# Kernel tuning notes

Measured on AMD Instinct MI355X. Metric: run time of the kernel, lower is better.

Reference implementation:

```python
import jax, jax.numpy as jnp
from jax import lax

D_MODEL = 1024
BATCH = 8
SEQ = 8192
DEPTH = 4
DEC_BATCH = 16
DEC_SEQ = 64

CHUNK = 64
N_MIXERS = 2
N_HGRN_LAYERS = (DEPTH + N_MIXERS - 1) // N_MIXERS
N_GLA_LAYERS = DEPTH // N_MIXERS
HGRN_HEAD_DIM = 128
HGRN_HEADS = D_MODEL // HGRN_HEAD_DIM
HGRN_WIDTH = HGRN_HEADS * HGRN_HEAD_DIM
GLA_HEADS = 4
GLA_KEY_DIM = D_MODEL // (2 * GLA_HEADS)
GLA_VAL_DIM = D_MODEL // GLA_HEADS
GLA_GATE_RANK = 16
GLA_TAU = 16.0
MEM_TOKENS = 256
MEM_HEADS = 4
MEM_HEAD_DIM = 128
MEM_WIDTH = MEM_HEADS * MEM_HEAD_DIM
D_FF = 2816
ALPHA = (2.0 * DEPTH) ** 0.25
BETA = (8.0 * DEPTH) ** -0.25
LN_EPS = 1e-5
RMS_EPS = 1e-6
GATE_CLAMP = 1.0 - 1e-6
HGRN_SPLITS = (HGRN_WIDTH, 2 * HGRN_WIDTH, 3 * HGRN_WIDTH, 4 * HGRN_WIDTH)
HGRN_IN = 4 * HGRN_WIDTH + MEM_WIDTH
HGRN_MIX_WIDTH = HGRN_WIDTH + MEM_WIDTH
GLA_QK = GLA_HEADS * GLA_KEY_DIM
GLA_V = GLA_HEADS * GLA_VAL_DIM
GLA_SPLITS = (GLA_QK, 2 * GLA_QK, 2 * GLA_QK + GLA_V, 2 * GLA_QK + 2 * GLA_V, 2 * GLA_QK + 2 * GLA_V + GLA_GATE_RANK)
GLA_IN = 2 * GLA_QK + 2 * GLA_V + GLA_GATE_RANK + MEM_WIDTH
GLA_MIX_WIDTH = GLA_V + MEM_WIDTH


def layer_norm(x, gain, bias):
    xf = x.astype(jnp.float32)
    mu = jnp.mean(xf, axis=-1, keepdims=True)
    var = jnp.mean(jnp.square(xf - mu), axis=-1, keepdims=True)
    return ((xf - mu) * lax.rsqrt(var + LN_EPS) * gain + bias).astype(x.dtype)


def swiglu(x, w_gate, w_up, w_down):
    return (jax.nn.silu(x @ w_gate) * (x @ w_up)) @ w_down


def gated_linear_attention(q, k, v, log_a, s0):
    B, L, H, K = q.shape
    V = v.shape[-1]
    C = min(CHUNK, L)
    N = L // C
    f32 = jnp.float32

    def chunks(t):
        return t.astype(f32).reshape(B, N, C, H, t.shape[-1]).swapaxes(0, 1)

    causal = jnp.tril(jnp.ones((C, C), dtype=bool))[None, :, :, None, None]

    def step(s, blk):
        qc, kc, vc, gc = blk
        b = jnp.cumsum(gc, axis=1)
        diff = b[:, :, None] - b[:, None]
        decay = jnp.where(causal, jnp.exp(jnp.minimum(diff, 0.0)), 0.0)
        scores = jnp.einsum('bthk,btshk,bshk->bhts', qc, decay, kc)
        o = (jnp.einsum('bhts,bshv->bthv', scores, vc)
             + jnp.einsum('bthk,bhkv->bthv', qc * jnp.exp(b), s))
        b_last = b[:, -1]
        s = (jnp.exp(b_last)[..., None] * s
             + jnp.einsum('bshk,bshv->bhkv', kc * jnp.exp(b_last[:, None] - b), vc))
        return s, o

    s_final, o = lax.scan(step, s0.astype(f32), (chunks(q), chunks(k), chunks(v), chunks(log_a)))
    return o.swapaxes(0, 1).reshape(B, L, H, V), s_final.astype(s0.dtype)


def head_rmsnorm_gate(o, gain, gate, dtype):
    B, L, H, V = o.shape
    o = o * lax.rsqrt(jnp.mean(o * o, axis=-1, keepdims=True) + RMS_EPS)
    return (o.reshape(B, L, H * V) * gain * jax.nn.silu(gate.astype(jnp.float32))).astype(dtype)


def hgrn2_mixer(x, w_in, lower_bound, norm_gain, s0):
    B, L, _ = x.shape
    q, f, i, g, xq = jnp.split(x @ w_in, HGRN_SPLITS, axis=-1)
    heads = lambda t: t.reshape(B, L, HGRN_HEADS, HGRN_HEAD_DIM)
    f32 = f.astype(jnp.float32)
    k = (1.0 - lower_bound) * jax.nn.sigmoid(-f32)
    log_f = jnp.log1p(-jnp.minimum(k, GATE_CLAMP))
    q = jax.nn.silu(q) * HGRN_HEAD_DIM ** -0.5
    o, s = gated_linear_attention(heads(q), heads(k), heads(i), heads(log_f), s0)
    return head_rmsnorm_gate(o, norm_gain, g, x.dtype), xq, s


def gla_mixer(x, w_in, w_gate2, b_gate, norm_gain, s0):
    B, L, _ = x.shape
    q, k, v, r, ga, xq = jnp.split(x @ w_in, GLA_SPLITS, axis=-1)
    heads_k = lambda t: t.reshape(B, L, GLA_HEADS, GLA_KEY_DIM)
    log_a = jax.nn.log_sigmoid((ga @ w_gate2 + b_gate).astype(jnp.float32)) / GLA_TAU
    o, s = gated_linear_attention(heads_k(q) * GLA_KEY_DIM ** -0.5, heads_k(k),
                                  v.reshape(B, L, GLA_HEADS, GLA_VAL_DIM), heads_k(log_a), s0)
    return head_rmsnorm_gate(o, norm_gain, r, x.dtype), xq, s


def memory_attention(xq, mem_k, mem_v):
    B, L, _ = xq.shape
    q = xq.reshape(B, L, MEM_HEADS, MEM_HEAD_DIM)
    s = jnp.einsum('blhd,bmhd->bhlm', q, mem_k).astype(jnp.float32) * MEM_HEAD_DIM ** -0.5
    p = jax.nn.softmax(s, axis=-1).astype(mem_v.dtype)
    return jnp.einsum('bhlm,bmhd->blhd', p, mem_v).reshape(B, L, MEM_WIDTH)


def run_trunk(x, mem_k, mem_v, s_hgrn, s_gla, ffn_w_gate, ffn_w_up, ffn_w_down, ln_gain, ln_bias,
              hgrn_w_in, hgrn_lb_logits, hgrn_norm, hgrn_w_out,
              gla_w_in, gla_w_gate2, gla_b_gate, gla_norm, gla_w_out):
    sm = jax.nn.softmax(hgrn_lb_logits.astype(jnp.float32), axis=0)
    lower_bounds = jnp.cumsum(sm, axis=0) - sm[0]
    new_h, new_g = [], []
    for layer in range(DEPTH):
        x = layer_norm(ALPHA * x + 0.5 * swiglu(x, ffn_w_gate[layer, 0], ffn_w_up[layer, 0], ffn_w_down[layer, 0]),
                       ln_gain[layer, 0], ln_bias[layer, 0])
        j = layer // N_MIXERS
        if layer % N_MIXERS == 0:
            mix, xq, s = hgrn2_mixer(x, hgrn_w_in[j], lower_bounds[j], hgrn_norm[j], s_hgrn[j])
            w_out = hgrn_w_out[j]
            new_h.append(s)
        else:
            mix, xq, s = gla_mixer(x, gla_w_in[j], gla_w_gate2[j], gla_b_gate[j], gla_norm[j], s_gla[j])
            w_out = gla_w_out[j]
            new_g.append(s)
        xo = memory_attention(xq, mem_k[layer], mem_v[layer])
        x = layer_norm(ALPHA * x + jnp.concatenate([mix, xo], axis=-1) @ w_out,
                       ln_gain[layer, 1], ln_bias[layer, 1])
        x = layer_norm(ALPHA * x + 0.5 * swiglu(x, ffn_w_gate[layer, 1], ffn_w_up[layer, 1], ffn_w_down[layer, 1]),
                       ln_gain[layer, 2], ln_bias[layer, 2])
    return x, jnp.stack(new_h), jnp.stack(new_g)


def setup_inputs(seed: int = 0) -> dict:
    key = jax.random.key(seed)
    ks = jax.random.split(key, 26)
    nrm = lambda k, shape, scale: jax.random.normal(k, shape, jnp.float32) * scale
    d = D_MODEL
    hgrn_col_scale = jnp.concatenate([jnp.ones((2 * HGRN_WIDTH,)), BETA * jnp.ones((HGRN_WIDTH,)),
                                      jnp.ones((HGRN_WIDTH + MEM_WIDTH,))])
    gla_col_scale = jnp.concatenate([jnp.ones((2 * GLA_QK,)), BETA * jnp.ones((GLA_V,)),
                                     jnp.ones((GLA_V + GLA_GATE_RANK + MEM_WIDTH,))])
    return {
        'x_prompt': nrm(ks[0], (BATCH, SEQ, d), 1.0),
        'x_sample': nrm(ks[1], (DEC_BATCH, DEC_SEQ, d), 1.0),
        'mem_prompt': nrm(ks[2], (BATCH, MEM_TOKENS, d), 1.0),
        'cache_mem_k': nrm(ks[3], (DEPTH, DEC_BATCH, MEM_TOKENS, MEM_HEADS, MEM_HEAD_DIM), 1.0),
        'cache_mem_v': nrm(ks[4], (DEPTH, DEC_BATCH, MEM_TOKENS, MEM_HEADS, MEM_HEAD_DIM), BETA),
        'state_hgrn': nrm(ks[5], (N_HGRN_LAYERS, DEC_BATCH, HGRN_HEADS, HGRN_HEAD_DIM, HGRN_HEAD_DIM), 0.5),
        'state_gla': nrm(ks[6], (N_GLA_LAYERS, DEC_BATCH, GLA_HEADS, GLA_KEY_DIM, GLA_VAL_DIM), 1.0),
        'ffn_w_gate': nrm(ks[7], (DEPTH, 2, d, D_FF), d ** -0.5),
        'ffn_w_up': nrm(ks[8], (DEPTH, 2, d, D_FF), d ** -0.5),
        'ffn_w_down': nrm(ks[9], (DEPTH, 2, D_FF, d), BETA * D_FF ** -0.5),
        'ln_gain': 1.0 + nrm(ks[10], (DEPTH, 3, d), 0.02),
        'ln_bias': nrm(ks[11], (DEPTH, 3, d), 0.02),
        'hgrn_w_in': nrm(ks[12], (N_HGRN_LAYERS, d, HGRN_IN), d ** -0.5) * hgrn_col_scale,
        'hgrn_lb_logits': nrm(ks[13], (N_HGRN_LAYERS, HGRN_WIDTH), 0.5),
        'hgrn_norm': 1.0 + nrm(ks[14], (N_HGRN_LAYERS, HGRN_WIDTH), 0.02),
        'hgrn_w_out': nrm(ks[15], (N_HGRN_LAYERS, HGRN_MIX_WIDTH, d), BETA * HGRN_MIX_WIDTH ** -0.5),
        'gla_w_in': nrm(ks[16], (N_GLA_LAYERS, d, GLA_IN), d ** -0.5) * gla_col_scale,
        'gla_w_gate2': nrm(ks[17], (N_GLA_LAYERS, GLA_GATE_RANK, GLA_QK), GLA_GATE_RANK ** -0.5),
        'gla_b_gate': nrm(ks[18], (N_GLA_LAYERS, GLA_QK), 0.1),
        'gla_norm': 1.0 + nrm(ks[19], (N_GLA_LAYERS, GLA_V), 0.02),
        'gla_w_out': nrm(ks[20], (N_GLA_LAYERS, GLA_MIX_WIDTH, d), BETA * GLA_MIX_WIDTH ** -0.5),
        'mem_w_k': nrm(ks[21], (DEPTH, d, MEM_WIDTH), d ** -0.5),
        'mem_w_v': nrm(ks[22], (DEPTH, d, MEM_WIDTH), BETA * d ** -0.5),
    }


def reference(x_prompt, x_sample, mem_prompt, cache_mem_k, cache_mem_v, state_hgrn, state_gla,
              ffn_w_gate, ffn_w_up, ffn_w_down, ln_gain, ln_bias,
              hgrn_w_in, hgrn_lb_logits, hgrn_norm, hgrn_w_out,
              gla_w_in, gla_w_gate2, gla_b_gate, gla_norm, gla_w_out, mem_w_k, mem_w_v):
    weights = (ffn_w_gate, ffn_w_up, ffn_w_down, ln_gain, ln_bias,
               hgrn_w_in, hgrn_lb_logits, hgrn_norm, hgrn_w_out,
               gla_w_in, gla_w_gate2, gla_b_gate, gla_norm, gla_w_out)
    b = x_prompt.shape[0]
    mem_k_prompt = jnp.einsum('bmd,ldc->lbmc', mem_prompt, mem_w_k).reshape(DEPTH, b, MEM_TOKENS, MEM_HEADS, MEM_HEAD_DIM)
    mem_v_prompt = jnp.einsum('bmd,ldc->lbmc', mem_prompt, mem_w_v).reshape(DEPTH, b, MEM_TOKENS, MEM_HEADS, MEM_HEAD_DIM)
    zeros_h = jnp.zeros((N_HGRN_LAYERS, b, HGRN_HEADS, HGRN_HEAD_DIM, HGRN_HEAD_DIM), x_prompt.dtype)
    zeros_g = jnp.zeros((N_GLA_LAYERS, b, GLA_HEADS, GLA_KEY_DIM, GLA_VAL_DIM), x_prompt.dtype)
    y_prompt, state_hgrn_prompt, state_gla_prompt = run_trunk(
        x_prompt, mem_k_prompt, mem_v_prompt, zeros_h, zeros_g, *weights)
    y_sample, state_hgrn_sample, state_gla_sample = run_trunk(
        x_sample, cache_mem_k, cache_mem_v, state_hgrn, state_gla, *weights)
    return (y_prompt, y_sample, state_hgrn_prompt, state_gla_prompt, mem_k_prompt, mem_v_prompt,
            state_hgrn_sample, state_gla_sample)
```

## Files before the change

kernel.hip:

```cpp
#include <hip/hip_runtime.h>
#include <hip/hip_cooperative_groups.h>
#include <cstdio>
namespace cg = cooperative_groups;

#ifndef ONE_LAUNCH
#define ONE_LAUNCH 1
#endif

#define LAS __attribute__((address_space(3)))
typedef unsigned short bf16_t;
typedef short bf16x8 __attribute__((ext_vector_type(8)));
typedef float f32x4 __attribute__((ext_vector_type(4)));
typedef float f32x2 __attribute__((ext_vector_type(2)));
typedef unsigned u32x4 __attribute__((ext_vector_type(4)));
typedef unsigned u32x2 __attribute__((ext_vector_type(2)));
typedef __bf16 nbf2 __attribute__((ext_vector_type(2)));

constexpr int D = 1024, MP = 65536, MS = 1024, MROWS = MP + MS, FF = 2816;
constexpr int HG_LD = 4608, GL_LD = 4096;
constexpr float ALPHA = 1.6817928305074292f;
constexpr int NTHR = 512;
constexpr int LDS_BYTES = 136 * 1024;
constexpr int LDS_X = 131072;

constexpr size_t O_Y = 0;
constexpr size_t O_SHP = (size_t)MROWS * D;
constexpr size_t O_SGP = O_SHP + 2u * 8 * 8 * 128 * 128;
constexpr size_t O_MK = O_SGP + 2u * 8 * 4 * 128 * 256;
constexpr size_t O_MV = O_MK + 4u * 2048 * 512;
constexpr size_t O_SHS = O_MV + 4u * 2048 * 512;
constexpr size_t O_SGS = O_SHS + 2u * 16 * 8 * 128 * 128;

constexpr size_t WS_WGU = 0;
constexpr size_t WS_WD = WS_WGU + 8ull * 5632 * 1024 * 2;
constexpr size_t WS_HWIN = WS_WD + 8ull * 1024 * 2816 * 2;
constexpr size_t WS_GWIN = WS_HWIN + 2ull * 4608 * 1024 * 2;
constexpr size_t WS_WOUT = WS_GWIN + 2ull * 4096 * 1024 * 2;
constexpr size_t WS_MEMW = WS_WOUT + 4ull * 1024 * 1536 * 2;
constexpr size_t WS_MEMP = WS_MEMW + 4096ull * 1024 * 2;
constexpr size_t WS_MKB = WS_MEMP + 2048ull * 1024 * 2;
constexpr size_t WS_MVB = WS_MKB + 4ull * 2048 * 512 * 2;
constexpr size_t WS_CKB = WS_MVB + 4ull * 2048 * 512 * 2;
constexpr size_t WS_CVB = WS_CKB + 4ull * 4096 * 512 * 2;
constexpr size_t WS_XN = WS_CVB + 4ull * 4096 * 512 * 2;
constexpr size_t WS_PROJ = WS_XN + (size_t)MROWS * 1024 * 2;
constexpr size_t WS_VEC = WS_PROJ + (size_t)MROWS * 4608 * 2;
constexpr size_t WS_BAR = WS_VEC + 3ull * (MROWS / 64) * 1024 * 4;
constexpr size_t WS_STATS = WS_BAR + 16384;
constexpr size_t WS_CV_WGU = WS_STATS + 12ull * MROWS * 8;
constexpr size_t WS_CV_HWIN = WS_CV_WGU + 8ull * 2 * 5632 * 4;
constexpr size_t WS_CV_GWIN = WS_CV_HWIN + 2ull * 2 * 4608 * 4;
constexpr size_t WS_ZERO_END = WS_CV_GWIN + 2ull * 2 * 4096 * 4;
constexpr size_t WS_END = WS_ZERO_END;

struct Params {
// ... 361 lines not shown
    const int lane = tid_ & 63, wv = tid_ >> 6;
    float gn[2][8];
#pragma unroll
    for (int hh = 0; hh < 2; ++hh)
#pragma unroll
        for (int i = 0; i < 8; ++i) gn[hh][i] = gain[hh * 512 + 8 * lane + i];
    const float invn = lanes_per_head == 16 ? (1.0f / 128.0f) : (1.0f / 256.0f);
    for (int row = lbid() * 8 + wv; row < MROWS; row += gridDim.x * 8) {
        bf16_t* pr = proj + (size_t)row * ld;
#pragma unroll
        for (int hh = 0; hh < 2; ++hh) {
            const u32x4 ov = *(const u32x4*)(pr + ocol + hh * 512 + 8 * lane), gv = *(const u32x4*)(pr + gcol + hh * 512 + 8 * lane);
            float o[8], g[8];
#pragma unroll
            for (int i = 0; i < 4; ++i) { o[2 * i] = bflo(ov[i]); o[2 * i + 1] = bfhi(ov[i]); g[2 * i] = bflo(gv[i]); g[2 * i + 1] = bfhi(gv[i]); }
            float s = 0.f;
#pragma unroll
            for (int i = 0; i < 8; ++i) s += o[i] * o[i];
            s += __shfl_xor(s, 1); s += __shfl_xor(s, 2); s += __shfl_xor(s, 4); s += __shfl_xor(s, 8);
            if (lanes_per_head == 32) s += __shfl_xor(s, 16);
            const float rs = 1.0f / sqrtf(s * invn + 1e-6f);
            float r[8];
#pragma unroll
            for (int i = 0; i < 8; ++i) r[i] = o[i] * rs * gn[hh][i] * g[i] * sigmoidf_(g[i]);
            u32x4 w; w.x = pk2(r[0], r[1]); w.y = pk2(r[2], r[3]); w.z = pk2(r[4], r[5]); w.w = pk2(r[6], r[7]);
            *(u32x4*)(pr + ocol + hh * 512 + 8 * lane) = w;
        }
    }
}

constexpr int MP_G = 0, MP_T = 32768, MP_KTT = 34816, MP_END = MP_KTT + 128 * 72 * 2;
static_assert(MP_END <= 131072, "prepass LDS");

struct PrepArgs {
    bf16_t* proj; int ld; size_t row0; int qcol, kcol, gcol; int gla;
    const float* lb0; const float* lb1; int lbj; const float* bgate;
    bf16_t* ktb;
    float* em; float* el; float* elm;
};

__device__ __forceinline__ void mixprep_item(LAS unsigned char* lds, const PrepArgs& a) {
    int tid_ = threadIdx.x; asm volatile("" : "+v"(tid_));
    const int tid = tid_;
    LAS float* G = (LAS float*)(lds + MP_G); LAS float* T = (LAS float*)(lds + MP_T); LAS bf16_t* KTT = (LAS bf16_t*)(lds + MP_KTT);
    const int t0 = tid >> 4, cv = tid & 15, c8 = cv * 8;
    float cA[8], cB[8];
#pragma unroll
    for (int i = 0; i < 8; ++i) {
        if (a.gla) { cA[i] = a.bgate[c8 + i]; cB[i] = 0.f; }
        else { float lb = 0.f; if (a.lbj == 1) lb = sigmoidf_(a.lb1[c8 + i] - a.lb0[c8 + i]); cA[i] = lb; cB[i] = 1.0f - lb; }
    }
    const float qscale = 0.08838834764831845f;
    bf16_t* base = a.proj + a.row0 * a.ld;
    float qv[2][8], kv[2][8];
#pragma unroll
    for (int rr = 0; rr < 2; ++rr) {
        const bf16_t* rp = base + (size_t)(t0 + 32 * rr) * a.ld + c8;
        const u32x4 rq = *(const u32x4*)(rp + a.qcol), rk = *(const u32x4*)(rp + a.kcol);
        u32x4 rg = {0u, 0u, 0u, 0u}; if (a.gla) rg = *(const u32x4*)(rp + a.gcol);
        float gvv[8];
#pragma unroll
        for (int i = 0; i < 8; ++i) {
            const unsigned uq = rq[i >> 1], uk = rk[i >> 1], ug = rg[i >> 1];
            const float q = (i & 1) ? bfhi(uq) : bflo(uq), k = (i & 1) ? bfhi(uk) : bflo(uk);
            if (a.gla) {
                const float g = ((i & 1) ? bfhi(ug) : bflo(ug)) + cA[i];
                qv[rr][i] = q * qscale; kv[rr][i] = k;
                gvv[i] = (fminf(g, 0.f) - __logf(1.0f + __expf(-fabsf(g)))) * (1.0f / 16.0f);
            } else {
                qv[rr][i] = q * sigmoidf_(q) * qscale;
                const float e = __expf(-k), r = 1.0f / (1.0f + e);
                kv[rr][i] = cB[i] * e * r;
                gvv[i] = __logf(fmaxf(cA[i] + cB[i] * r, 1e-6f));
            }
        }
        LAS float* gp = G + (t0 + 32 * rr) * 128 + c8;
        *(LAS f32x4*)gp = (f32x4){gvv[0], gvv[1], gvv[2], gvv[3]}; *(LAS f32x4*)(gp + 4) = (f32x4){gvv[4], gvv[5], gvv[6], gvv[7]};
    }
    __syncthreads();
    { const int k = tid & 127, sg = tid >> 7; float run = 0.f;
#pragma unroll
      for (int i = 0; i < 16; ++i) { run += G[(16 * sg + i) * 128 + k]; G[(16 * sg + i) * 128 + k] = run; }
      T[sg * 128 + k] = run; }
    __syncthreads();
    {
        float tA[8], tB[8], tC[8], bmid[8], blast[8];
        { const f32x4 x0 = *(const LAS f32x4*)(T + c8), x1 = *(const LAS f32x4*)(T + c8 + 4), y0 = *(const LAS f32x4*)(T + 128 + c8), y1 = *(const LAS f32x4*)(T + 128 + c8 + 4),
              z0 = *(const LAS f32x4*)(T + 256 + c8), z1 = *(const LAS f32x4*)(T + 256 + c8 + 4);
          const f32x4 m0 = *(const LAS f32x4*)(G + 31 * 128 + c8), m1 = *(const LAS f32x4*)(G + 31 * 128 + c8 + 4), l0 = *(const LAS f32x4*)(G + 63 * 128 + c8), l1 = *(const LAS f32x4*)(G + 63 * 128 + c8 + 4);
#pragma unroll
          for (int i = 0; i < 4; ++i) { tA[i] = x0[i]; tA[4 + i] = x1[i]; tB[i] = x0[i] + y0[i]; tB[4 + i] = x1[i] + y1[i]; tC[i] = tB[i] + z0[i]; tC[4 + i] = tB[4 + i] + z1[i];
              bmid[i] = m0[i] + tA[i]; bmid[4 + i] = m1[i] + tA[4 + i]; blast[i] = l0[i] + tC[i]; blast[4 + i] = l1[i] + tC[4 + i]; } }
#pragma unroll
        for (int rr = 0; rr < 2; ++rr) {
            const int t = t0 + 32 * rr, sg = t >> 4;
            const f32x4 g0 = *(const LAS f32x4*)(G + t * 128 + c8), g1 = *(const LAS f32x4*)(G + t * 128 + c8 + 4);
            float qt[8], kt[8];
#pragma unroll
            for (int i = 0; i < 8; ++i) {
                const float off = sg == 0 ? 0.f : (sg == 1 ? tA[i] : (sg == 2 ? tB[i] : tC[i]));
                const float b = (i < 4 ? g0[i & 3] : g1[i & 3]) + off;
                qt[i] = qv[rr][i] * __expf(fminf(b - bmid[i], 80.f));
                kt[i] = kv[rr][i] * __expf(fminf(bmid[i] - b, 80.f));
            }
            bf16_t* rp = base + (size_t)t * a.ld + c8;
            u32x4 w;
            w.x = pk2(qt[0], qt[1]); w.y = pk2(qt[2], qt[3]); w.z = pk2(qt[4], qt[5]); w.w = pk2(qt[6], qt[7]); *(u32x4*)(rp + a.qcol) = w;
            w.x = pk2(kt[0], kt[1]); w.y = pk2(kt[2], kt[3]); w.z = pk2(kt[4], kt[5]); w.w = pk2(kt[6], kt[7]); *(u32x4*)(rp + a.kcol) = w;
#pragma unroll
            for (int i = 0; i < 4; ++i) { KTT[(c8 + 2 * i) * 72 + t] = (bf16_t)(w[i] & 0xffffu); KTT[(c8 + 2 * i + 1) * 72 + t] = (bf16_t)(w[i] >> 16); }
        }
        if (t0 == 0) {
            f32x4 v0, v1;
#pragma unroll
            for (int i = 0; i < 4; ++i) { v0[i] = __expf(bmid[i]); v1[i] = __expf(bmid[4 + i]); }
            *(f32x4*)(a.em + c8) = v0; *(f32x4*)(a.em + c8 + 4) = v1;
#pragma unroll
            for (int i = 0; i < 4; ++i) { v0[i] = __expf(blast[i]); v1[i] = __expf(blast[4 + i]); }
            *(f32x4*)(a.el + c8) = v0; *(f32x4*)(a.el + c8 + 4) = v1;
#pragma unroll
            for (int i = 0; i < 4; ++i) { v0[i] = __expf(blast[i] - bmid[i]); v1[i] = __expf(blast[4 + i] - bmid[4 + i]); }
            *(f32x4*)(a.elm + c8) = v0; *(f32x4*)(a.elm + c8 + 4) = v1;
        }
    }
    __syncthreads();
    { const int k = tid >> 2, j = tid & 3;
      const u32x4 w0 = *(const LAS u32x4*)(KTT + k * 72 + 16 * j), w1 = *(const LAS u32x4*)(KTT + k * 72 + 16 * j + 8);
      *(u32x4*)(a.ktb + k * 64 + 16 * j) = w0; *(u32x4*)(a.ktb + k * 64 + 16 * j + 8) = w1; }
    __syncthreads();
}

constexpr int MX_QT = 0, MX_KT = MX_QT + 17408, MX_KTT = MX_KT + 17408, MX_VT = MX_KTT + 18432, MX_PP = MX_VT + 4608, MX_ST = MX_PP + 9216, MX_END = MX_ST + 8704;
static_assert(MX_END <= 131072, "mixer LDS");

struct ChainArgs {
    bf16_t* proj; int ld; size_t row0; int nchunks;
    int qcol, kcol, vcol;
    const bf16_t* ktb;
    size_t ktb_stride;
    const float* em; const float* el; const float* elm; int vec_stride;
    const float* s0; float* sout; int sstride;
};

__device__ __forceinline__ void mixer_chain(LAS unsigned char* lds, const ChainArgs& a) {
    int tid_ = threadIdx.x; asm volatile("" : "+v"(tid_));
    const int tid = tid_, wid = __builtin_amdgcn_readfirstlane(tid >> 6), lane = tid & 63, fr = lane & 15, fq = lane >> 4;
    LAS bf16_t* QT = (LAS bf16_t*)(lds + MX_QT); LAS bf16_t* KT = (LAS bf16_t*)(lds + MX_KT); LAS bf16_t* KTT = (LAS bf16_t*)(lds + MX_KTT);
    LAS bf16_t* VT = (LAS bf16_t*)(lds + MX_VT); LAS bf16_t* PP = (LAS bf16_t*)(lds + MX_PP); LAS bf16_t* ST = (LAS bf16_t*)(lds + MX_ST);
    const int t0 = tid >> 4, c8 = (tid & 15) * 8;
    f32x4 Sacc[2];
#pragma unroll
    for (int vi = 0; vi < 2; ++vi)
#pragma unroll
        for (int j = 0; j < 4; ++j) Sacc[vi][j] = a.s0 ? a.s0[(size_t)(16 * wid + 4 * fq + j) * a.sstride + 16 * vi + fr] : 0.f;
    u32x4 rq[2], rk[2], rkt[2], rv; f32x4 vem, vel, velm;
    rv = (u32x4){0u, 0u, 0u, 0u};
    auto issue_loads = [&](int c) {
        const bf16_t* base = a.proj + (a.row0 + (size_t)c * 64) * a.ld;
#pragma unroll
        for (int rr = 0; rr < 2; ++rr) { const bf16_t* rp = base + (size_t)(t0 + 32 * rr) * a.ld + c8; rq[rr] = *(const u32x4*)(rp + a.qcol); rk[rr] = *(const u32x4*)(rp + a.kcol); }
        const bf16_t* kp = a.ktb + (size_t)c * a.ktb_stride + (tid >> 2) * 64 + 16 * (tid & 3);
// ... 17 lines not shown
        __syncthreads();
        { const int ti = wid >> 1;
#pragma unroll
          for (int sh = 0; sh < 2; ++sh) { const int si = 2 * (wid & 1) + sh; f32x4 pa = {0.f, 0.f, 0.f, 0.f};
              if (si <= ti) {
#pragma unroll
                  for (int kk = 0; kk < 4; ++kk) { const bf16x8 A = *(const LAS bf16x8*)(KT + (16 * si + fr) * 136 + 32 * kk + 8 * fq), B = *(const LAS bf16x8*)(QT + (16 * ti + fr) * 136 + 32 * kk + 8 * fq); pa = MFMA16(A, B, pa); }
                  if (si == ti) {
#pragma unroll
                      for (int j = 0; j < 4; ++j) if (4 * fq + j > fr) pa[j] = 0.f; }
              }
              u32x2 w; w.x = pk2(pa[0], pa[1]); w.y = pk2(pa[2], pa[3]); *(LAS u32x2*)(PP + (16 * ti + fr) * 72 + 16 * si + 4 * fq) = w; } }
        __syncthreads();
        { const int ti = wid >> 1, vi = wid & 1; f32x4 o = {0.f, 0.f, 0.f, 0.f};
#pragma unroll
          for (int kk = 0; kk < 2; ++kk) { const bf16x8 A = *(const LAS bf16x8*)(VT + (16 * vi + fr) * 72 + 32 * kk + 8 * fq), B = *(const LAS bf16x8*)(PP + (16 * ti + fr) * 72 + 32 * kk + 8 * fq); o = MFMA16(A, B, o); }
#pragma unroll
          for (int kk = 0; kk < 4; ++kk) { const bf16x8 A = *(const LAS bf16x8*)(ST + (16 * vi + fr) * 136 + 32 * kk + 8 * fq), B = *(const LAS bf16x8*)(QT + (16 * ti + fr) * 136 + 32 * kk + 8 * fq); o = MFMA16(A, B, o); }
          u32x2 w; w.x = pk2(o[0], o[1]); w.y = pk2(o[2], o[3]);
          *(u32x2*)(a.proj + (a.row0 + (size_t)c * 64 + 16 * ti + fr) * a.ld + a.vcol + 16 * vi + 4 * fq) = w; }
#pragma unroll
        for (int vi = 0; vi < 2; ++vi) { f32x4 u = {0.f, 0.f, 0.f, 0.f};
#pragma unroll
            for (int kk = 0; kk < 2; ++kk) { const bf16x8 A = *(const LAS bf16x8*)(KTT + (16 * wid + fr) * 72 + 32 * kk + 8 * fq), B = *(const LAS bf16x8*)(VT + (16 * vi + fr) * 72 + 32 * kk + 8 * fq); u = MFMA16(A, B, u); }
            Sacc[vi] = Sacc[vi] * cel + u * celm; }
        __syncthreads();
    }
#pragma unroll
    for (int vi = 0; vi < 2; ++vi)
#pragma unroll
        for (int j = 0; j < 4; ++j) a.sout[(size_t)(16 * wid + 4 * fq + j) * a.sstride + 16 * vi + fr] = Sacc[vi][j];
}

constexpr int AT_PITCH = 264;
__device__ __forceinline__ void mem_attn(LAS unsigned char* lds, const bf16_t* Kb, const bf16_t* Vb, bf16_t* Q, int ld, int nrows) {
    int tid_ = threadIdx.x; asm volatile("" : "+v"(tid_));
    const int tid = tid_, wid = __builtin_amdgcn_readfirstlane(tid >> 6), lane = tid & 63, fr = lane & 15, fq = lane >> 4;
    LAS bf16_t* VT = (LAS bf16_t*)lds;
#pragma unroll
    for (int it = 0; it < 8; ++it) { const int idx = tid + NTHR * it, key = idx >> 4, v8 = (idx & 15) * 8; const u32x4 v = *(const u32x4*)(Vb + (size_t)key * 512 + v8);
#pragma unroll
        for (int i = 0; i < 8; ++i) VT[(v8 + i) * AT_PITCH + key] = (bf16_t)((i & 1) ? (v[i >> 1] >> 16) : (v[i >> 1] & 0xffffu)); }
    __syncthreads();
    const float sc = 0.08838834764831845f;
    for (int q0 = wid * 16; q0 < nrows; q0 += 128) {
        bf16x8 Qf0, Qf1, Qf2, Qf3;
        { const bf16_t* qp = Q + (size_t)(q0 + fr) * ld + 8 * fq; Qf0 = *(const bf16x8*)(qp); Qf1 = *(const bf16x8*)(qp + 32); Qf2 = *(const bf16x8*)(qp + 64); Qf3 = *(const bf16x8*)(qp + 96); }
        f32x4 s[16];
#pragma unroll
        for (int a = 0; a < 16; ++a) {
            const bf16_t* kp = Kb + (size_t)(16 * a + fr) * 512 + 8 * fq;
            f32x4 t = {0.f, 0.f, 0.f, 0.f};
            t = MFMA16(*(const bf16x8*)(kp), Qf0, t); t = MFMA16(*(const bf16x8*)(kp + 32), Qf1, t); t = MFMA16(*(const bf16x8*)(kp + 64), Qf2, t); t = MFMA16(*(const bf16x8*)(kp + 96), Qf3, t);
            s[a] = t;
            if ((a & 1) == 1) asm volatile("" ::: "memory");
        }
        float mx = -3.0e38f;
#pragma unroll
        for (int a = 0; a < 16; ++a) mx = fmaxf(fmaxf(mx, fmaxf(s[a][0], s[a][1])), fmaxf(s[a][2], s[a][3]));
        mx = fmaxf(mx, __shfl_xor(mx, 16)); mx = fmaxf(mx, __shfl_xor(mx, 32));
        float sum = 0.f; u32x2 pk[16];
#pragma unroll
        for (int a = 0; a < 16; ++a) { const float e0 = __expf((s[a][0] - mx) * sc), e1 = __expf((s[a][1] - mx) * sc), e2 = __expf((s[a][2] - mx) * sc), e3 = __expf((s[a][3] - mx) * sc);
            sum += (e0 + e1) + (e2 + e3); pk[a].x = pk2(e0, e1); pk[a].y = pk2(e2, e3); }
        sum += __shfl_xor(sum, 16); sum += __shfl_xor(sum, 32);
        const float inv = 1.0f / sum;
        f32x4 o[8];
#pragma unroll
        for (int dt = 0; dt < 8; ++dt) o[dt] = (f32x4){0.f, 0.f, 0.f, 0.f};
#pragma unroll
        for (int ap = 0; ap < 8; ++ap) {
            const u32x4 bv = {pk[2 * ap].x, pk[2 * ap].y, pk[2 * ap + 1].x, pk[2 * ap + 1].y};
            const bf16x8 B = __builtin_bit_cast(bf16x8, bv);
#pragma unroll
            for (int dt = 0; dt < 8; ++dt) {
                const u32x2 lo = *(const LAS u32x2*)(VT + (16 * dt + fr) * AT_PITCH + 32 * ap + 4 * fq), hi = *(const LAS u32x2*)(VT + (16 * dt + fr) * AT_PITCH + 32 * ap + 16 + 4 * fq);
                const u32x4 av = {lo.x, lo.y, hi.x, hi.y};
                o[dt] = MFMA16(__builtin_bit_cast(bf16x8, av), B, o[dt]);
            }
        }
#pragma unroll
        for (int dt = 0; dt < 8; ++dt) { u32x2 w; w.x = pk2(o[dt][0] * inv, o[dt][1] * inv); w.y = pk2(o[dt][2] * inv, o[dt][3] * inv);
            *(u32x2*)(Q + (size_t)(q0 + fr) * ld + 16 * dt + 4 * fq) = w; }
    }
    __syncthreads();
}

constexpr int NCHUNK = MROWS / 64;
__device__ __forceinline__ void mixprep_phase(LAS unsigned char* lds, const Params& p, int layer) {
    const int j = layer >> 1, gla = layer & 1, w = lbid(), G = gridDim.x;
    bf16_t* proj = (bf16_t*)(p.ws + WS_PROJ);
    const int ld = gla ? GL_LD : HG_LD, nh = gla ? 4 : 8;
    bf16_t* ktb = (bf16_t*)(p.ws + WS_XN);
    float* vec = (float*)(p.ws + WS_VEC);
    const int xq = gla ? 3584 : 4096;
    for (int it = w; it < 256 + 64; it += G) {
        const bf16_t* Kb; const bf16_t* Vb; bf16_t* Qp; int nrows;
        if (it < 256) { const int bh = it >> 3, grp = it & 7, b = bh >> 2, h = bh & 3;
            Kb = (const bf16_t*)(p.ws + WS_MKB) + ((size_t)layer * 2048 + b * 256) * 512 + h * 128;
            Vb = (const bf16_t*)(p.ws + WS_MVB) + ((size_t)layer * 2048 + b * 256) * 512 + h * 128;
            Qp = proj + ((size_t)b * 8192 + grp * 1024) * ld + xq + h * 128; nrows = 1024;
        } else { const int bh = it - 256, b = bh >> 2, h = bh & 3;
            Kb = (const bf16_t*)(p.ws + WS_CKB) + ((size_t)layer * 4096 + b * 256) * 512 + h * 128;
            Vb = (const bf16_t*)(p.ws + WS_CVB) + ((size_t)layer * 4096 + b * 256) * 512 + h * 128;
            Qp = proj + ((size_t)MP + b * 64) * ld + xq + h * 128; nrows = 64;
        }
        mem_attn(lds, Kb, Vb, Qp, ld, nrows);
    }
    for (int it = w; it < NCHUNK * nh; it += G) {
        const int ci = it / nh, h = it % nh;
        PrepArgs a;
        a.proj = proj; a.ld = ld; a.row0 = (size_t)ci * 64; a.gla = gla; a.lbj = j;
        if (gla) { a.qcol = h * 128; a.kcol = 512 + h * 128; a.gcol = 1024 + h * 128; a.bgate = p.in[18] + j * 512 + h * 128; a.lb0 = a.lb1 = nullptr; }
        else { a.qcol = h * 128; a.kcol = 1024 + h * 128; a.gcol = 0; a.bgate = nullptr; a.lb0 = p.in[13] + h * 128; a.lb1 = p.in[13] + 1024 + h * 128; }
        a.ktb = ktb + ((size_t)ci * nh + h) * 8192;
        a.em = vec + (size_t)ci * 1024 + h * 128; a.el = a.em + (size_t)NCHUNK * 1024; a.elm = a.el + (size_t)NCHUNK * 1024;
        mixprep_item(lds, a);
    }
}
__device__ __forceinline__ void chain_phase(LAS unsigned char* lds, const Params& p, int layer) {
    const int j = layer >> 1, gla = layer & 1, w = lbid(), G = gridDim.x;
    bf16_t* proj = (bf16_t*)(p.ws + WS_PROJ);
    const int ld = gla ? GL_LD : HG_LD;
    const int nvs = gla ? 8 : 4, nh = gla ? 4 : 8, vdim = gla ? 256 : 128;
    const bf16_t* ktb = (const bf16_t*)(p.ws + WS_XN);
    const float* vec = (const float*)(p.ws + WS_VEC);
    const int n_prompt = 8 * nh * nvs  , n_sample = 16 * nh * nvs  ;
    for (int it = w; it < n_prompt + n_sample; it += G) {
        const bool smp = it >= n_prompt; const int id = smp ? it - n_prompt : it;
        const int lo = id & 7, rest = id >> 3, vs = rest % nvs, hi = rest / nvs, bh = lo + 8 * hi, b = bh / nh, h = bh % nh;
        ChainArgs a;
        a.proj = proj; a.ld = ld;
        a.row0 = smp ? (size_t)MP + (size_t)b * 64 : (size_t)b * 8192; a.nchunks = smp ? 1 : 128;
        const int ci0 = smp ? 1024 + b : b * 128;
        if (gla) { a.qcol = h * 128; a.kcol = 512 + h * 128; a.vcol = 2560 + h * 256 + 32 * vs; }
        else { a.qcol = h * 128; a.kcol = 1024 + h * 128; a.vcol = 3072 + h * 128 + 32 * vs; }
        a.ktb = ktb + ((size_t)ci0 * nh + h) * 8192; a.ktb_stride = (size_t)nh * 8192;
        a.em = vec + (size_t)ci0 * 1024 + h * 128; a.el = a.em + (size_t)NCHUNK * 1024; a.elm = a.el + (size_t)NCHUNK * 1024; a.vec_stride = 1024;
        const size_t per_b = (size_t)nh * 128 * vdim, so = ((size_t)b * nh + h) * 128 * vdim + 32 * vs;
        if (smp) { a.s0 = (gla ? p.in[6] : p.in[5]) + (size_t)j * 16 * per_b + so; a.sout = p.out + (gla ? O_SGS : O_SHS) + (size_t)j * 16 * per_b + so; }
        else { a.s0 = nullptr; a.sout = p.out + (gla ? O_SGP : O_SHP) + (size_t)j * 8 * per_b + so; }
        a.sstride = vdim;
        mixer_chain(lds, a);
    }
}

#define XB_TMO      128
#define XB_XCNT(j)  (256  + 64 * (j))
#define XB_XSUB(j)  (1280 + 64 * (j))
#define XB_XGEN(j)  (2304 + 64 * (j))
#define XB_TOP      3328
// ... 25 lines not shown
    nloc = mine > 0u ? mine : 1u; nx = cnt > 0u ? cnt : 1u;
}
__device__ __forceinline__ void xcd_barrier(const XcdBarrier& b) {
    asm volatile("s_waitcnt vmcnt(0)" ::: "memory");
    __syncthreads();
    if (threadIdx.x == 0) {
        unsigned* bar = b.bar;
        __builtin_amdgcn_s_waitcnt(0);
        unsigned nloc = b.st[0], nx = b.st[1];
        if (nloc == 0u) { xcd_barrier_complete(bar, b.x, nloc, nx); b.st[0] = nloc; b.st[1] = nx; }
        const unsigned old = xb_add(&bar[XB_XSUB(b.x)], 1u);
        const unsigned gen = old / nloc;
        if (old + 1u == (gen + 1u) * nloc) {
            __builtin_amdgcn_fence(__ATOMIC_RELEASE, "agent");
            asm volatile("s_waitcnt vmcnt(0)" ::: "memory");
            const unsigned og = xb_add(&bar[XB_TOP], 1u);
            const unsigned tg = og / nx;
            if (og + 1u == (tg + 1u) * nx) xb_add(&bar[XB_TOPGEN], 1u);
            else XB_SPIN(xb_ld(&bar[XB_TOPGEN]) == tg, bar);
            __builtin_amdgcn_fence(__ATOMIC_ACQUIRE, "agent");
            xb_add(&bar[XB_XGEN(b.x)], 1u);
            asm volatile("s_waitcnt vmcnt(0)" ::: "memory");
        } else {
            XB_SPIN(xb_ld(&bar[XB_XGEN(b.x)]) == gen, bar);
            __builtin_amdgcn_fence(__ATOMIC_ACQUIRE, "agent");
            asm volatile("s_waitcnt vmcnt(0)" ::: "memory");
        }
    }
    __syncthreads();
}

constexpr int PPL = 9;
constexpr int NPHASE = 2 + 4 * PPL + 1;
constexpr int LDS_ST_OFF = 135168;
#define WSB(off) ((bf16_t*)(p.ws + (off)))
#define STATS(li) ((float*)(p.ws + WS_STATS) + (size_t)(li) * MROWS * 2)
__global__ void __launch_bounds__(NTHR, 2) trunk_fwd(Params p) {
    extern __shared__ __attribute__((aligned(16))) unsigned char lds_raw[];
    LAS unsigned char* lds = (LAS unsigned char*)lds_raw;
    if (p.ph_hi - p.ph_lo > 1) {
        if (threadIdx.x < 4) ((LAS unsigned*)(lds + LDS_ST_OFF))[threadIdx.x] = 0u;
        __syncthreads();
        (void)xcd_barrier_post((unsigned*)(p.ws + WS_BAR), (volatile LAS unsigned*)(lds + LDS_ST_OFF));
    }
    for (int ph = p.ph_lo; ph < p.ph_hi; ++ph) {
        if (ph == 0) prep_phase(lds, p);
        else if (ph == 1) { Epi E{EPI_MEMKV, nullptr, 0, nullptr, 0.f, p.out + O_MK, p.out + O_MV, WSB(WS_MKB), WSB(WS_MVB), nullptr, nullptr, nullptr, nullptr, nullptr};
            gemm_phase<EPI_MEMKV>(lds, WSB(WS_MEMP), 1024, WSB(WS_MEMW), 2048, 4096, 1024, E); }
        else if (ph == NPHASE - 1) ln_phase(p.out + O_Y, nullptr, p.in[10] + 11 * 1024, p.in[11] + 11 * 1024);
        else {
            const int layer = (ph - 2) / PPL, s = (ph - 2) % PPL, gla = layer & 1, j = layer >> 1;
            if (s == 0 || s == 7) {
                const int lf = layer * 2 + (s == 7), li = (s == 7) ? 3 * layer + 1 : 3 * layer - 1;
                const float* cv = (const float*)(p.ws + WS_CV_WGU) + (size_t)lf * 2 * 5632;
                Epi E{EPI_SWIGLU, WSB(WS_PROJ), FF, nullptr, 0.f, nullptr, nullptr, nullptr, nullptr, li >= 0 ? STATS(li) : nullptr, cv, cv + 5632, nullptr, nullptr};
                gemm_phase<EPI_SWIGLU>(lds, WSB(WS_XN), 1024, WSB(WS_WGU) + (size_t)lf * 5632 * 1024, MROWS, 5632, 1024, E); }
            else if (s == 1 || s == 8) {
                const int lf = layer * 2 + (s == 8), li_in = (s == 8) ? 3 * layer + 1 : 3 * layer - 1, li_out = (s == 8) ? 3 * layer + 2 : 3 * layer;
                Epi E{EPI_RES, nullptr, 0, p.out + O_Y, 0.5f, nullptr, nullptr, nullptr, nullptr, li_in >= 0 ? STATS(li_in) : nullptr,
                      li_in >= 0 ? p.in[10] + li_in * 1024 : nullptr, li_in >= 0 ? p.in[11] + li_in * 1024 : nullptr, STATS(li_out), WSB(WS_XN)};
                gemm_phase<EPI_RES>(lds, WSB(WS_PROJ), FF, WSB(WS_WD) + (size_t)lf * 1024 * FF, MROWS, 1024, FF, E); }
            else if (s == 2) {
                const int li = 3 * layer;
                const float* cv = gla ? (const float*)(p.ws + WS_CV_GWIN) + (size_t)j * 2 * 4096 : (const float*)(p.ws + WS_CV_HWIN) + (size_t)j * 2 * 4608;
                Epi E{EPI_BF16, WSB(WS_PROJ), gla ? GL_LD : HG_LD, nullptr, 0.f, nullptr, nullptr, nullptr, nullptr, STATS(li), cv, cv + (gla ? 4096 : 4608), nullptr, nullptr};
                if (gla) gemm_phase<EPI_BF16>(lds, WSB(WS_XN), 1024, WSB(WS_GWIN) + (size_t)j * 4096 * 1024, MROWS, 4096, 1024, E);
                else gemm_phase<EPI_BF16>(lds, WSB(WS_XN), 1024, WSB(WS_HWIN) + (size_t)j * 4608 * 1024, MROWS, 4608, 1024, E); }
// ... 48 lines not shown
```

Before: 17.29 ms.

## Prefetch next mixer-prep chunk loads and stage memory-attention keys in LDS

The mixer prepass now assigns one head per block and loops over chunks with a fixed stride, issuing the global loads for the next chunk before the scan and barriers of the current one, so load latency overlaps compute. Memory attention also copies K into LDS alongside the transposed V, so the MFMA score loop reads keys from LDS instead of strided global memory. LDS per block grows from 136 to 144 KB, which may limit occupancy at two blocks per CU. The fixed head-per-block mapping assumes the grid size is a multiple of the head count; otherwise some work could be skipped or uneven.

```diff
diff --git a/kernel.hip b/kernel.hip
--- a/kernel.hip
+++ b/kernel.hip
@@ -20,7 +20,9 @@
 constexpr int HG_LD = 4608, GL_LD = 4096;
 constexpr float ALPHA = 1.6817928305074292f;
 constexpr int NTHR = 512;
-constexpr int LDS_BYTES = 136 * 1024;
+constexpr int LDS_BYTES = 144 * 1024;
+constexpr int LDS_ST_OFF = 143360;
+constexpr int NCHUNK = MROWS / 64;
 constexpr int LDS_X = 131072;
 
 constexpr size_t O_Y = 0;
@@ -448,14 +450,8 @@
 constexpr int MP_G = 0, MP_T = 32768, MP_KTT = 34816, MP_END = MP_KTT + 128 * 72 * 2;
 static_assert(MP_END <= 131072, "prepass LDS");
 
-struct PrepArgs {
-    bf16_t* proj; int ld; size_t row0; int qcol, kcol, gcol; int gla;
-    const float* lb0; const float* lb1; int lbj; const float* bgate;
-    bf16_t* ktb;
-    float* em; float* el; float* elm;
-};
-
-__device__ __forceinline__ void mixprep_item(LAS unsigned char* lds, const PrepArgs& a) {
+__device__ __forceinline__ void mixprep_loop(LAS unsigned char* lds, bf16_t* proj, int ld, int qcol, int kcol, int gcol, int gla, const float* lb0, const float* lb1, int lbj, const float* bgate,
+                                             bf16_t* ktb_h, int nh, float* vec_h, int ci0, int cstep) {
     int tid_ = threadIdx.x; asm volatile("" : "+v"(tid_));
     const int tid = tid_;
     LAS float* G = (LAS float*)(lds + MP_G); LAS float* T = (LAS float*)(lds + MP_T); LAS bf16_t* KTT = (LAS bf16_t*)(lds + MP_KTT);
@@ -463,86 +459,95 @@
     float cA[8], cB[8];
 #pragma unroll
     for (int i = 0; i < 8; ++i) {
-        if (a.gla) { cA[i] = a.bgate[c8 + i]; cB[i] = 0.f; }
-        else { float lb = 0.f; if (a.lbj == 1) lb = sigmoidf_(a.lb1[c8 + i] - a.lb0[c8 + i]); cA[i] = lb; cB[i] = 1.0f - lb; }
+        if (gla) { cA[i] = bgate[c8 + i]; cB[i] = 0.f; }
+        else { float lb = 0.f; if (lbj == 1) lb = sigmoidf_(lb1[c8 + i] - lb0[c8 + i]); cA[i] = lb; cB[i] = 1.0f - lb; }
     }
     const float qscale = 0.08838834764831845f;
-    bf16_t* base = a.proj + a.row0 * a.ld;
-    float qv[2][8], kv[2][8];
-#pragma unroll
-    for (int rr = 0; rr < 2; ++rr) {
-        const bf16_t* rp = base + (size_t)(t0 + 32 * rr) * a.ld + c8;
-        const u32x4 rq = *(const u32x4*)(rp + a.qcol), rk = *(const u32x4*)(rp + a.kcol);
-        u32x4 rg = {0u, 0u, 0u, 0u}; if (a.gla) rg = *(const u32x4*)(rp + a.gcol);
-        float gvv[8];
-#pragma unroll
-        for (int i = 0; i < 8; ++i) {
-            const unsigned uq = rq[i >> 1], uk = rk[i >> 1], ug = rg[i >> 1];
-            const float q = (i & 1) ? bfhi(uq) : bflo(uq), k = (i & 1) ? bfhi(uk) : bflo(uk);
-            if (a.gla) {
-                const float g = ((i & 1) ? bfhi(ug) : bflo(ug)) + cA[i];
-                qv[rr][i] = q * qscale; kv[rr][i] = k;
-                gvv[i] = (fminf(g, 0.f) - __logf(1.0f + __expf(-fabsf(g)))) * (1.0f / 16.0f);
-            } else {
-                qv[rr][i] = q * sigmoidf_(q) * qscale;
-                const float e = __expf(-k), r = 1.0f / (1.0f + e);
-                kv[rr][i] = cB[i] * e * r;
-                gvv[i] = __logf(fmaxf(cA[i] + cB[i] * r, 1e-6f));
+    u32x4 rq[2], rk[2], rg[2];
+    rg[0] = rg[1] = (u32x4){0u, 0u, 0u, 0u};
+    auto issue_loads = [&](int ci) {
+        const bf16_t* base = proj + (size_t)ci * 64 * ld;
+#pragma unroll
+        for (int rr = 0; rr < 2; ++rr) { const bf16_t* rp = base + (size_t)(t0 + 32 * rr) * ld + c8; rq[rr] = *(const u32x4*)(rp + qcol); rk[rr] = *(const u32x4*)(rp + kcol); if (gla) rg[rr] = *(const u32x4*)(rp + gcol); }
+    };
+    if (ci0 < NCHUNK) issue_loads(ci0);
+    for (int ci = ci0; ci < NCHUNK; ci += cstep) {
+        bf16_t* base = proj + (size_t)ci * 64 * ld;
+        float qv[2][8], kv[2][8];
+#pragma unroll
+        for (int rr = 0; rr < 2; ++rr) {
+            float gvv[8];
+#pragma unroll
+            for (int i = 0; i < 8; ++i) {
+                const unsigned uq = rq[rr][i >> 1], uk = rk[rr][i >> 1], ug = rg[rr][i >> 1];
+                const float q = (i & 1) ? bfhi(uq) : bflo(uq), k = (i & 1) ? bfhi(uk) : bflo(uk);
+                if (gla) {
+                    const float g = ((i & 1) ? bfhi(ug) : bflo(ug)) + cA[i];
+                    qv[rr][i] = q * qscale; kv[rr][i] = k;
+                    gvv[i] = (fminf(g, 0.f) - __logf(1.0f + __expf(-fabsf(g)))) * (1.0f / 16.0f);
+                } else {
+                    qv[rr][i] = q * sigmoidf_(q) * qscale;
+                    const float e = __expf(-k), r = 1.0f / (1.0f + e);
+                    kv[rr][i] = cB[i] * e * r;
+                    gvv[i] = __logf(fmaxf(cA[i] + cB[i] * r, 1e-6f));
+                }
             }
-        }
-        LAS float* gp = G + (t0 + 32 * rr) * 128 + c8;
-        *(LAS f32x4*)gp = (f32x4){gvv[0], gvv[1], gvv[2], gvv[3]}; *(LAS f32x4*)(gp + 4) = (f32x4){gvv[4], gvv[5], gvv[6], gvv[7]};
-    }
-    __syncthreads();
-    { const int k = tid & 127, sg = tid >> 7; float run = 0.f;
-#pragma unroll
-      for (int i = 0; i < 16; ++i) { run += G[(16 * sg + i) * 128 + k]; G[(16 * sg + i) * 128 + k] = run; }
-      T[sg * 128 + k] = run; }
-    __syncthreads();
-    {
-        float tA[8], tB[8], tC[8], bmid[8], blast[8];
-        { const f32x4 x0 = *(const LAS f32x4*)(T + c8), x1 = *(const LAS f32x4*)(T + c8 + 4), y0 = *(const LAS f32x4*)(T + 128 + c8), y1 = *(const LAS f32x4*)(T + 128 + c8 + 4),
-              z0 = *(const LAS f32x4*)(T + 256 + c8), z1 = *(const LAS f32x4*)(T + 256 + c8 + 4);
-          const f32x4 m0 = *(const LAS f32x4*)(G + 31 * 128 + c8), m1 = *(const LAS f32x4*)(G + 31 * 128 + c8 + 4), l0 = *(const LAS f32x4*)(G + 63 * 128 + c8), l1 = *(const LAS f32x4*)(G + 63 * 128 + c8 + 4);
-#pragma unroll
-          for (int i = 0; i < 4; ++i) { tA[i] = x0[i]; tA[4 + i] = x1[i]; tB[i] = x0[i] + y0[i]; tB[4 + i] = x1[i] + y1[i]; tC[i] = tB[i] + z0[i]; tC[4 + i] = tB[4 + i] + z1[i];
-              bmid[i] = m0[i] + tA[i]; bmid[4 + i] = m1[i] + tA[4 + i]; blast[i] = l0[i] + tC[i]; blast[4 + i] = l1[i] + tC[4 + i]; } }
-#pragma unroll
-        for (int rr = 0; rr < 2; ++rr) {
-            const int t = t0 + 32 * rr, sg = t >> 4;
-            const f32x4 g0 = *(const LAS f32x4*)(G + t * 128 + c8), g1 = *(const LAS f32x4*)(G + t * 128 + c8 + 4);
-            float qt[8], kt[8];
-#pragma unroll
-            for (int i = 0; i < 8; ++i) {
-                const float off = sg == 0 ? 0.f : (sg == 1 ? tA[i] : (sg == 2 ? tB[i] : tC[i]));
-                const float b = (i < 4 ? g0[i & 3] : g1[i & 3]) + off;
-                qt[i] = qv[rr][i] * __expf(fminf(b - bmid[i], 80.f));
-                kt[i] = kv[rr][i] * __expf(fminf(bmid[i] - b, 80.f));
+            LAS float* gp = G + (t0 + 32 * rr) * 128 + c8;
+            *(LAS f32x4*)gp = (f32x4){gvv[0], gvv[1], gvv[2], gvv[3]}; *(LAS f32x4*)(gp + 4) = (f32x4){gvv[4], gvv[5], gvv[6], gvv[7]};
+        }
+        if (ci + cstep < NCHUNK) issue_loads(ci + cstep);
+        __syncthreads();
+        { const int k = tid & 127, sg = tid >> 7; float run = 0.f;
+#pragma unroll
+          for (int i = 0; i < 16; ++i) { run += G[(16 * sg + i) * 128 + k]; G[(16 * sg + i) * 128 + k] = run; }
+          T[sg * 128 + k] = run; }
+        __syncthreads();
+        {
+            float tA[8], tB[8], tC[8], bmid[8], blast[8];
+            { const f32x4 x0 = *(const LAS f32x4*)(T + c8), x1 = *(const LAS f32x4*)(T + c8 + 4), y0 = *(const LAS f32x4*)(T + 128 + c8), y1 = *(const LAS f32x4*)(T + 128 + c8 + 4),
+                  z0 = *(const LAS f32x4*)(T + 256 + c8), z1 = *(const LAS f32x4*)(T + 256 + c8 + 4);
+              const f32x4 m0 = *(const LAS f32x4*)(G + 31 * 128 + c8), m1 = *(const LAS f32x4*)(G + 31 * 128 + c8 + 4), l0 = *(const LAS f32x4*)(G + 63 * 128 + c8), l1 = *(const LAS f32x4*)(G + 63 * 128 + c8 + 4);
+#pragma unroll
+              for (int i = 0; i < 4; ++i) { tA[i] = x0[i]; tA[4 + i] = x1[i]; tB[i] = x0[i] + y0[i]; tB[4 + i] = x1[i] + y1[i]; tC[i] = tB[i] + z0[i]; tC[4 + i] = tB[4 + i] + z1[i];
+                  bmid[i] = m0[i] + tA[i]; bmid[4 + i] = m1[i] + tA[4 + i]; blast[i] = l0[i] + tC[i]; blast[4 + i] = l1[i] + tC[4 + i]; } }
+#pragma unroll
+            for (int rr = 0; rr < 2; ++rr) {
+                const int t = t0 + 32 * rr, sg = t >> 4;
+                const f32x4 g0 = *(const LAS f32x4*)(G + t * 128 + c8), g1 = *(const LAS f32x4*)(G + t * 128 + c8 + 4);
+                float qt[8], kt[8];
+#pragma unroll
+                for (int i = 0; i < 8; ++i) {
+                    const float off = sg == 0 ? 0.f : (sg == 1 ? tA[i] : (sg == 2 ? tB[i] : tC[i]));
+                    const float b = (i < 4 ? g0[i & 3] : g1[i & 3]) + off;
+                    qt[i] = qv[rr][i] * __expf(fminf(b - bmid[i], 80.f));
+                    kt[i] = kv[rr][i] * __expf(fminf(bmid[i] - b, 80.f));
+                }
+                bf16_t* rp = base + (size_t)t * ld + c8;
+                u32x4 w;
+                w.x = pk2(qt[0], qt[1]); w.y = pk2(qt[2], qt[3]); w.z = pk2(qt[4], qt[5]); w.w = pk2(qt[6], qt[7]); *(u32x4*)(rp + qcol) = w;
+                w.x = pk2(kt[0], kt[1]); w.y = pk2(kt[2], kt[3]); w.z = pk2(kt[4], kt[5]); w.w = pk2(kt[6], kt[7]); *(u32x4*)(rp + kcol) = w;
+#pragma unroll
+                for (int i = 0; i < 4; ++i) { KTT[(c8 + 2 * i) * 72 + t] = (bf16_t)(w[i] & 0xffffu); KTT[(c8 + 2 * i + 1) * 72 + t] = (bf16_t)(w[i] >> 16); }
             }
-            bf16_t* rp = base + (size_t)t * a.ld + c8;
-            u32x4 w;
-            w.x = pk2(qt[0], qt[1]); w.y = pk2(qt[2], qt[3]); w.z = pk2(qt[4], qt[5]); w.w = pk2(qt[6], qt[7]); *(u32x4*)(rp + a.qcol) = w;
-            w.x = pk2(kt[0], kt[1]); w.y = pk2(kt[2], kt[3]); w.z = pk2(kt[4], kt[5]); w.w = pk2(kt[6], kt[7]); *(u32x4*)(rp + a.kcol) = w;
-#pragma unroll
-            for (int i = 0; i < 4; ++i) { KTT[(c8 + 2 * i) * 72 + t] = (bf16_t)(w[i] & 0xffffu); KTT[(c8 + 2 * i + 1) * 72 + t] = (bf16_t)(w[i] >> 16); }
-        }
-        if (t0 == 0) {
-            f32x4 v0, v1;
-#pragma unroll
-            for (int i = 0; i < 4; ++i) { v0[i] = __expf(bmid[i]); v1[i] = __expf(bmid[4 + i]); }
-            *(f32x4*)(a.em + c8) = v0; *(f32x4*)(a.em + c8 + 4) = v1;
-#pragma unroll
-            for (int i = 0; i < 4; ++i) { v0[i] = __expf(blast[i]); v1[i] = __expf(blast[4 + i]); }
-            *(f32x4*)(a.el + c8) = v0; *(f32x4*)(a.el + c8 + 4) = v1;
-#pragma unroll
-            for (int i = 0; i < 4; ++i) { v0[i] = __expf(blast[i] - bmid[i]); v1[i] = __expf(blast[4 + i] - bmid[4 + i]); }
-            *(f32x4*)(a.elm + c8) = v0; *(f32x4*)(a.elm + c8 + 4) = v1;
-        }
-    }
-    __syncthreads();
-    { const int k = tid >> 2, j = tid & 3;
-      const u32x4 w0 = *(const LAS u32x4*)(KTT + k * 72 + 16 * j), w1 = *(const LAS u32x4*)(KTT + k * 72 + 16 * j + 8);
-      *(u32x4*)(a.ktb + k * 64 + 16 * j) = w0; *(u32x4*)(a.ktb + k * 64 + 16 * j + 8) = w1; }
+            if (t0 == 0) {
+                float* em = vec_h + (size_t)ci * 1024; float* el = em + (size_t)NCHUNK * 1024; float* elm = el + (size_t)NCHUNK * 1024;
+                f32x4 v0, v1;
+#pragma unroll
+                for (int i = 0; i < 4; ++i) { v0[i] = __expf(bmid[i]); v1[i] = __expf(bmid[4 + i]); }
+                *(f32x4*)(em + c8) = v0; *(f32x4*)(em + c8 + 4) = v1;
+#pragma unroll
+                for (int i = 0; i < 4; ++i) { v0[i] = __expf(blast[i]); v1[i] = __expf(blast[4 + i]); }
+                *(f32x4*)(el + c8) = v0; *(f32x4*)(el + c8 + 4) = v1;
+#pragma unroll
+                for (int i = 0; i < 4; ++i) { v0[i] = __expf(blast[i] - bmid[i]); v1[i] = __expf(blast[4 + i] - bmid[4 + i]); }
+                *(f32x4*)(elm + c8) = v0; *(f32x4*)(elm + c8 + 4) = v1;
+            }
+        }
+        __syncthreads();
+        { const int k = tid >> 2, j = tid & 3; bf16_t* ktb = ktb_h + (size_t)ci * nh * 8192;
+          const u32x4 w0 = *(const LAS u32x4*)(KTT + k * 72 + 16 * j), w1 = *(const LAS u32x4*)(KTT + k * 72 + 16 * j + 8);
+          *(u32x4*)(ktb + k * 64 + 16 * j) = w0; *(u32x4*)(ktb + k * 64 + 16 * j + 8) = w1; }
+    }
     __syncthreads();
 }
 
@@ -626,13 +631,16 @@
         for (int j = 0; j < 4; ++j) a.sout[(size_t)(16 * wid + 4 * fq + j) * a.sstride + 16 * vi + fr] = Sacc[vi][j];
 }
 
-constexpr int AT_PITCH = 264;
+constexpr int AT_PITCH = 264, AT_KOFF = 128 * AT_PITCH * 2, AT_KP = 136;
+static_assert(AT_KOFF + 256 * AT_KP * 2 <= LDS_ST_OFF, "attention LDS");
 __device__ __forceinline__ void mem_attn(LAS unsigned char* lds, const bf16_t* Kb, const bf16_t* Vb, bf16_t* Q, int ld, int nrows) {
     int tid_ = threadIdx.x; asm volatile("" : "+v"(tid_));
     const int tid = tid_, wid = __builtin_amdgcn_readfirstlane(tid >> 6), lane = tid & 63, fr = lane & 15, fq = lane >> 4;
     LAS bf16_t* VT = (LAS bf16_t*)lds;
-#pragma unroll
-    for (int it = 0; it < 8; ++it) { const int idx = tid + NTHR * it, key = idx >> 4, v8 = (idx & 15) * 8; const u32x4 v = *(const u32x4*)(Vb + (size_t)key * 512 + v8);
+    LAS bf16_t* KS = (LAS bf16_t*)(lds + AT_KOFF);
+#pragma unroll
+    for (int it = 0; it < 8; ++it) { const int idx = tid + NTHR * it, key = idx >> 4, v8 = (idx & 15) * 8; const u32x4 v = *(const u32x4*)(Vb + (size_t)key * 512 + v8), kx = *(const u32x4*)(Kb + (size_t)key * 512 + v8);
+        *(LAS u32x4*)(KS + key * AT_KP + v8) = kx;
 #pragma unroll
         for (int i = 0; i < 8; ++i) VT[(v8 + i) * AT_PITCH + key] = (bf16_t)((i & 1) ? (v[i >> 1] >> 16) : (v[i >> 1] & 0xffffu)); }
     __syncthreads();
@@ -643,11 +651,11 @@
         f32x4 s[16];
 #pragma unroll
         for (int a = 0; a < 16; ++a) {
-            const bf16_t* kp = Kb + (size_t)(16 * a + fr) * 512 + 8 * fq;
+            const LAS bf16_t* kp = KS + (16 * a + fr) * AT_KP + 8 * fq;
             f32x4 t = {0.f, 0.f, 0.f, 0.f};
-            t = MFMA16(*(const bf16x8*)(kp), Qf0, t); t = MFMA16(*(const bf16x8*)(kp + 32), Qf1, t); t = MFMA16(*(const bf16x8*)(kp + 64), Qf2, t); t = MFMA16(*(const bf16x8*)(kp + 96), Qf3, t);
+            t = MFMA16(*(const LAS bf16x8*)(kp), Qf0, t); t = MFMA16(*(const LAS bf16x8*)(kp + 32), Qf1, t); t = MFMA16(*(const LAS bf16x8*)(kp + 64), Qf2, t); t = MFMA16(*(const LAS bf16x8*)(kp + 96), Qf3, t);
             s[a] = t;
-            if ((a & 1) == 1) asm volatile("" ::: "memory");
+            if ((a & 3) == 3) asm volatile("" ::: "memory");
         }
         float mx = -3.0e38f;
 #pragma unroll
@@ -680,7 +688,6 @@
     __syncthreads();
 }
 
-constexpr int NCHUNK = MROWS / 64;
 __device__ __forceinline__ void mixprep_phase(LAS unsigned char* lds, const Params& p, int layer) {
     const int j = layer >> 1, gla = layer & 1, w = lbid(), G = gridDim.x;
     bf16_t* proj = (bf16_t*)(p.ws + WS_PROJ);
@@ -701,16 +708,10 @@
         }
         mem_attn(lds, Kb, Vb, Qp, ld, nrows);
     }
-    for (int it = w; it < NCHUNK * nh; it += G) {
-        const int ci = it / nh, h = it % nh;
-        PrepArgs a;
-        a.proj = proj; a.ld = ld; a.row0 = (size_t)ci * 64; a.gla = gla; a.lbj = j;
-        if (gla) { a.qcol = h * 128; a.kcol = 512 + h * 128; a.gcol = 1024 + h * 128; a.bgate = p.in[18] + j * 512 + h * 128; a.lb0 = a.lb1 = nullptr; }
-        else { a.qcol = h * 128; a.kcol = 1024 + h * 128; a.gcol = 0; a.bgate = nullptr; a.lb0 = p.in[13] + h * 128; a.lb1 = p.in[13] + 1024 + h * 128; }
-        a.ktb = ktb + ((size_t)ci * nh + h) * 8192;
-        a.em = vec + (size_t)ci * 1024 + h * 128; a.el = a.em + (size_t)NCHUNK * 1024; a.elm = a.el + (size_t)NCHUNK * 1024;
-        mixprep_item(lds, a);
-    }
+    { const int h = w % nh;
+      mixprep_loop(lds, proj, ld, h * 128, (gla ? 512 : 1024) + h * 128, gla ? 1024 + h * 128 : 0, gla,
+                   gla ? nullptr : p.in[13] + h * 128, gla ? nullptr : p.in[13] + 1024 + h * 128, j, gla ? p.in[18] + j * 512 + h * 128 : nullptr,
+                   ktb + (size_t)h * 8192, nh, vec + h * 128, w / nh, G / nh); }
 }
 __device__ __forceinline__ void chain_phase(LAS unsigned char* lds, const Params& p, int layer) {
     const int j = layer >> 1, gla = layer & 1, w = lbid(), G = gridDim.x;
@@ -802,7 +803,6 @@
 
 constexpr int PPL = 9;
 constexpr int NPHASE = 2 + 4 * PPL + 1;
-constexpr int LDS_ST_OFF = 135168;
 #define WSB(off) ((bf16_t*)(p.ws + (off)))
 #define STATS(li) ((float*)(p.ws + WS_STATS) + (size_t)(li) * MROWS * 2)
 __global__ void __launch_bounds__(NTHR, 2) trunk_fwd(Params p) {
```

Measured after the change: 16.72 ms. 3.3% less time.
